# Optimization experiments

Hardware: AMD Instinct MI355X
Metric: run time of the kernel (lower is better)

Reference implementation:

```python
"""Hybrid parallel-head-group backbone for a diffusion / flow-matching generator over latent tokens.

Each of DEPTH layers (macaron, adaLN-modulated, pre-RMSNorm):
  x   <- x + 1/2 * gate1 * SwiGLU_1(mod(rmsnorm(x)))
  x   <- x + gate2 * W_out [ GQA-axial-rope | chunked spatial-gating MLP | differential attention ](mod(rmsnorm(x)) W_in)
  x   <- x + 1/2 * gate3 * SwiGLU_2(mod(rmsnorm(x)))
with (shift, scale, gate) from SiLU(c) for latent tokens and SiLU(c_ctx) for context tokens, through the same per-layer map.
Context tokens are an un-noised prefix sharing all layer weights: they read only context tokens, latent tokens read
all latent tokens plus all context tokens (one softmax), the chunk MLP treats context and latent as separate sequences.

Inputs:  x (BATCH, SEQ, D_MODEL), c (BATCH, D_MODEL), ctx (BATCH, CTX_LEN, D_MODEL), c_ctx (D_MODEL,), stacked per-layer weights.
Output:  final-RMSNorm latent stream (BATCH, SEQ, D_MODEL).
"""
import math
import jax, jax.numpy as jnp
from jax import lax
import numpy as np

D_MODEL = 1024
BATCH = 4
SEQ = 8192
DEPTH = 4

GRID_W = 64
CTX_LEN = 256
BLOCK_Q = 128
CHUNK = 128
ROPE_BASE = 10000.0
EPS = 1e-6

A_HEADS = 6
A_KV_HEADS = 2
A_GROUP = A_HEADS // A_KV_HEADS
A_HEAD_DIM = 64
A_WIDTH = A_HEADS * A_HEAD_DIM
B_GROUPS = 4
B_GROUP_DIM = 64
B_WIDTH = B_GROUPS * B_GROUP_DIM
C_HEADS = 4
C_QK_DIM = 48
C_V_DIM = 2 * C_QK_DIM
C_WIDTH = C_HEADS * C_V_DIM
MIX_WIDTH = A_WIDTH + B_WIDTH + C_WIDTH
IN_SIZES = (A_WIDTH, A_KV_HEADS * A_HEAD_DIM, A_KV_HEADS * A_HEAD_DIM,
            B_WIDTH, B_WIDTH,
            2 * C_HEADS * C_QK_DIM, 2 * C_HEADS * C_QK_DIM, C_WIDTH)
IN_WIDTH = 2304
D_FF = 2816
N_MOD = 9


def rms_norm(x, gain):
    xf = x.astype(jnp.float32)
    y = xf * lax.rsqrt(jnp.mean(xf * xf, axis=-1, keepdims=True) + EPS)
    return (y * gain.astype(jnp.float32)).astype(x.dtype)


def modulate(x, gain, shift, scale):
    return rms_norm(x, gain) * (1 + scale) + shift


def swiglu(h, w_in, w_out):
    gate, up = jnp.split(h @ w_in, 2, axis=-1)
    return (jax.nn.silu(gate) * up) @ w_out


def axial_angles(n, dim):
    """Row / column rotary angles for n grid tokens; each axis gets dim//2 rotary dims."""
    rows = n // GRID_W
    row = jnp.repeat(jnp.arange(rows, dtype=jnp.float32), GRID_W)
    col = jnp.tile(jnp.arange(GRID_W, dtype=jnp.float32), rows)
    half = dim // 2
    freqs = 1.0 / (ROPE_BASE ** (jnp.arange(0, half, 2, dtype=jnp.float32) / half))
    return row[:, None] * freqs, col[:, None] * freqs


def rope_rotate(x, ang):
    m = ang.shape[-1]
    shape = (1, ang.shape[0]) + (1,) * (x.ndim - 3) + (m,)
    cos = jnp.cos(ang).reshape(shape).astype(x.dtype)
    sin = jnp.sin(ang).reshape(shape).astype(x.dtype)
    x1, x2 = x[..., :m], x[..., m:]
    return jnp.concatenate([x1 * cos - x2 * sin, x2 * cos + x1 * sin], axis=-1)


def axial_rope(x, ang_row, ang_col):
    half = x.shape[-1] // 2
    return jnp.concatenate([rope_rotate(x[..., :half], ang_row),
                            rope_rotate(x[..., half:], ang_col)], axis=-1)


def sweep_query_blocks(fn, q):
    """Apply fn to consecutive BLOCK_Q-query blocks of q (B, n, ...) and reassemble."""
    b, n = q.shape[:2]
    qb = jnp.moveaxis(q.reshape((b, n // BLOCK_Q, BLOCK_Q) + q.shape[2:]), 1, 0)
    ob = jnp.moveaxis(lax.map(fn, qb), 0, 1)
    return ob.reshape((b, n) + ob.shape[3:])


def gqa_attend(q, k, v):
    s = jnp.einsum("bqhgd,bkhd->bhgqk", q, k).astype(jnp.float32) * (A_HEAD_DIM ** -0.5)
    p = jax.nn.softmax(s, axis=-1).astype(v.dtype)
    return jnp.einsum("bhgqk,bkhd->bqhgd", p, v)


def diff_attend(q, k, v, lam):
    s = jnp.einsum("bqchd,bkchd->bchqk", q, k).astype(jnp.float32) * (C_QK_DIM ** -0.5)
    p = jax.nn.softmax(s, axis=-1)
    a = (p[:, 0] - lam * p[:, 1]).astype(v.dtype)
    return jnp.einsum("bhqk,bkhe->bqhe", a, v)


def chunk_spatial_gate(u, v, w_s, b_s):
    b, n, _ = v.shape
    vc = v.reshape(b, n // CHUNK, CHUNK, B_GROUPS, B_GROUP_DIM)
    mixed = jnp.einsum("gpq,bnqgc->bnpgc", w_s, vc) + b_s.T[:, :, None]
    return u * mixed.reshape(b, n, B_WIDTH)


def split_heads(p):
    lead = p.shape[:2]
    idx = [int(i) for i in np.cumsum(IN_SIZES)[:-1]]
    qa, ka, va, u, v, qc, kc, vc = jnp.split(p, idx, axis=-1)
    return (qa.reshape(lead + (A_HEADS, A_HEAD_DIM)),
            ka.reshape(lead + (A_KV_HEADS, A_HEAD_DIM)),
            va.reshape(lead + (A_KV_HEADS, A_HEAD_DIM)),
            u, v,
            qc.reshape(lead + (2, C_HEADS, C_QK_DIM)),
            kc.reshape(lead + (2, C_HEADS, C_QK_DIM)),
            vc.reshape(lead + (C_HEADS, C_V_DIM)))


def token_mixing(hx, hc, w_in, w_out, g_q, g_k, g_v, w_s, b_s, lam_vecs, g_sub,
                 layer, ang_a, ang_c, with_ctx_out):
    """Parallel head groups on latent tokens hx (B, n, D) and context tokens hc (B, L, D)."""
    b, n, _ = hx.shape
    L = hc.shape[1]
    qa_x, ka_x, va_x, u_x, v_x, qc_x, kc_x, vc_x = split_heads(hx @ w_in)
    qa_c, ka_c, va_c, u_c, v_c, qc_c, kc_c, vc_c = split_heads(hc @ w_in)

    qa_x = axial_rope(rms_norm(qa_x, g_q), *ang_a)
    ka_x = axial_rope(rms_norm(ka_x, g_k), *ang_a)
    qa_c = rms_norm(qa_c, g_q)
    ka_c = rms_norm(ka_c, g_k)
    ka_all = jnp.concatenate([ka_x, ka_c], axis=1)
    va_all = jnp.concatenate([va_x, va_c], axis=1)
    ya_x = sweep_query_blocks(lambda qb: gqa_attend(qb, ka_all, va_all),
                              qa_x.reshape(b, n, A_KV_HEADS, A_GROUP, A_HEAD_DIM)).reshape(b, n, A_WIDTH)

    yb_x = chunk_spatial_gate(jax.nn.gelu(u_x), rms_norm(jax.nn.gelu(v_x), g_v), w_s, b_s)

    lambda_init = 0.8 - 0.6 * math.exp(-0.3 * layer)
    lv = lam_vecs.astype(jnp.float32)
    lam = jnp.exp(jnp.sum(lv[0] * lv[1])) - jnp.exp(jnp.sum(lv[2] * lv[3])) + lambda_init
    qc_x = axial_rope(qc_x, *ang_c)
    kc_x = axial_rope(kc_x, *ang_c)
    kc_all = jnp.concatenate([kc_x, kc_c], axis=1)
    vc_all = jnp.concatenate([vc_x, vc_c], axis=1)
    yc_x = sweep_query_blocks(lambda qb: diff_attend(qb, kc_all, vc_all, lam), qc_x)
    yc_x = (rms_norm(yc_x, g_sub) * (1.0 - lambda_init)).reshape(b, n, C_WIDTH)

    out_x = jnp.concatenate([ya_x, yb_x, yc_x], axis=-1) @ w_out
    if not with_ctx_out:
        return out_x, None

    ya_c = gqa_attend(qa_c.reshape(b, L, A_KV_HEADS, A_GROUP, A_HEAD_DIM), ka_c, va_c).reshape(b, L, A_WIDTH)
    yb_c = chunk_spatial_gate(jax.nn.gelu(u_c), rms_norm(jax.nn.gelu(v_c), g_v), w_s, b_s)
    yc_c = (rms_norm(diff_attend(qc_c, kc_c, vc_c, lam), g_sub) * (1.0 - lambda_init)).reshape(b, L, C_WIDTH)
    out_c = jnp.concatenate([ya_c, yb_c, yc_c], axis=-1) @ w_out
    return out_x, out_c


def setup_inputs(seed: int = 0) -> dict:
    key = jax.random.key(seed)
    ks = jax.random.split(key, 24)
    f32 = jnp.float32
    nrm = lambda k, shape, s: jax.random.normal(k, shape, f32) * s
    gain = lambda k, shape: 1.0 + 0.05 * jax.random.normal(k, shape, f32)
    return {
        "x": nrm(ks[0], (BATCH, SEQ, D_MODEL), 1.0),
        "c": nrm(ks[1], (BATCH, D_MODEL), 1.0),
        "ctx": nrm(ks[2], (BATCH, CTX_LEN, D_MODEL), 1.0),
        "c_ctx": nrm(ks[3], (D_MODEL,), 1.0),
        "w_mod": nrm(ks[4], (DEPTH, D_MODEL, N_MOD * D_MODEL), 0.5 * D_MODEL ** -0.5),
        "b_mod": nrm(ks[5], (DEPTH, N_MOD * D_MODEL), 0.02),
        "g_ffn1": gain(ks[6], (DEPTH, D_MODEL)),
        "w_ffn1_in": nrm(ks[7], (DEPTH, D_MODEL, 2 * D_FF), D_MODEL ** -0.5),
        "w_ffn1_out": nrm(ks[8], (DEPTH, D_FF, D_MODEL), D_FF ** -0.5),
        "g_mix": gain(ks[9], (DEPTH, D_MODEL)),
        "w_mix_in": nrm(ks[10], (DEPTH, D_MODEL, IN_WIDTH), D_MODEL ** -0.5),
        "w_mix_out": nrm(ks[11], (DEPTH, MIX_WIDTH, D_MODEL), MIX_WIDTH ** -0.5),
        "g_qnorm": gain(ks[12], (DEPTH, A_HEAD_DIM)),
        "g_knorm": gain(ks[13], (DEPTH, A_HEAD_DIM)),
        "g_vnorm": gain(ks[14], (DEPTH, B_WIDTH)),
        "w_spatial": nrm(ks[15], (DEPTH, B_GROUPS, CHUNK, CHUNK), CHUNK ** -0.5),
        "b_spatial": gain(ks[16], (DEPTH, B_GROUPS, CHUNK)),
        "lambda_vecs": nrm(ks[17], (DEPTH, 4, C_QK_DIM), 0.1),
        "g_subln": gain(ks[18], (DEPTH, C_V_DIM)),
        "g_ffn2": gain(ks[19], (DEPTH, D_MODEL)),
        "w_ffn2_in": nrm(ks[20], (DEPTH, D_MODEL, 2 * D_FF), D_MODEL ** -0.5),
        "w_ffn2_out": nrm(ks[21], (DEPTH, D_FF, D_MODEL), D_FF ** -0.5),
        "g_final": gain(ks[22], (D_MODEL,)),
    }


def reference(x, c, ctx, c_ctx, w_mod, b_mod, g_ffn1, w_ffn1_in, w_ffn1_out, g_mix, w_mix_in,
              w_mix_out, g_qnorm, g_knorm, g_vnorm, w_spatial, b_spatial, lambda_vecs, g_subln,
              g_ffn2, w_ffn2_in, w_ffn2_out, g_final):
    n = x.shape[1]
    ang_a = axial_angles(n, A_HEAD_DIM)
    ang_c = axial_angles(n, C_QK_DIM)
    sc = jax.nn.silu(c)
    scc = jax.nn.silu(c_ctx)
    for l in range(DEPTH):
        last = l == DEPTH - 1
        mx = jnp.split((sc @ w_mod[l] + b_mod[l])[:, None, :], N_MOD, axis=-1)
        mc = jnp.split(scc @ w_mod[l] + b_mod[l], N_MOD, axis=-1)
        x = x + 0.5 * mx[2] * swiglu(modulate(x, g_ffn1[l], mx[0], mx[1]), w_ffn1_in[l], w_ffn1_out[l])
        ctx = ctx + 0.5 * mc[2] * swiglu(modulate(ctx, g_ffn1[l], mc[0], mc[1]), w_ffn1_in[l], w_ffn1_out[l])
        yx, yc = token_mixing(modulate(x, g_mix[l], mx[3], mx[4]), modulate(ctx, g_mix[l], mc[3], mc[4]),
                              w_mix_in[l], w_mix_out[l], g_qnorm[l], g_knorm[l], g_vnorm[l],
                              w_spatial[l], b_spatial[l], lambda_vecs[l], g_subln[l],
                              l, ang_a, ang_c, not last)
        x = x + mx[5] * yx
        x = x + 0.5 * mx[8] * swiglu(modulate(x, g_ffn2[l], mx[6], mx[7]), w_ffn2_in[l], w_ffn2_out[l])
        if not last:
            ctx = ctx + mc[5] * yc
            ctx = ctx + 0.5 * mc[8] * swiglu(modulate(ctx, g_ffn2[l], mc[6], mc[7]), w_ffn2_in[l], w_ffn2_out[l])
    return rms_norm(x, g_final)
```

## Files before the change

kernel.hip:

```cpp
#include <hip/hip_runtime.h>
#include <hip/hip_cooperative_groups.h>
#include <cstdio>
#include <cstdint>
namespace cg = cooperative_groups;

#define LAS __attribute__((address_space(3)))
typedef unsigned short bf16_t;
typedef short bf16x8 __attribute__((ext_vector_type(8)));
typedef float f32x4 __attribute__((ext_vector_type(4)));
typedef float f32x2 __attribute__((ext_vector_type(2)));
typedef float f32x16 __attribute__((ext_vector_type(16)));
typedef unsigned u32x4 __attribute__((ext_vector_type(4)));
typedef unsigned u32x2 __attribute__((ext_vector_type(2)));

constexpr int DM = 1024, NB = 4, SEQ = 8192, DEPTH = 4, CTXL = 256, FF = 2816, NMOD = 9;
constexpr int RL = NB * SEQ;
constexpr int RC = NB * CTXL;
constexpr int R = RL + RC;
constexpr int INW = 2304;
constexpr float EPS = 1e-6f;
constexpr float LOG2E = 1.4426950408889634f;
constexpr int NTHREADS = 512, NWAVES = 8;

constexpr size_t MiB = 1u << 20;
// ... 402 lines not shown
#pragma unroll
                    for (int bj = 0; bj < 2; ++bj) { const f32x4 v0 = acc[ai][bj][m][0], v1 = acc[ai][bj][m][1]; u32x4 w;
                        w.x = cvt_pk_bf16(gelu_tanh_f(v0[0]), gelu_tanh_f(v0[1])); w.y = cvt_pk_bf16(gelu_tanh_f(v0[2]), gelu_tanh_f(v0[3]));
                        w.z = cvt_pk_bf16(gelu_tanh_f(v1[0]), gelu_tanh_f(v1[1])); w.w = cvt_pk_bf16(gelu_tanh_f(v1[2]), gelu_tanh_f(v1[3]));
                        *(u32x4*)(rowp + bj * HALF) = w; } }
        } else {
#pragma unroll
            for (int bj = 0; bj < 2; ++bj) {
                const int j = (u.pn - 4) * 256 + 128 * bj + 32 * wc + 8 * fq;
                const int which = j >= 384 ? 1 : 0; const int rem = j - which * 384; const int ch = rem / 48; const int sidx = rem - ch * 48;
                const int blk = sidx >= 24 ? 1 : 0; const int ii = sidx - blk * 24;
                bf16_t* dst = (bf16_t*)(mx + (which ? MX_KC : MX_QC)) + (size_t)ch * R * 48 + sidx;
                const float qs = which ? 1.0f : 0.14433756729740643f * LOG2E;
                float fq4[4];
#pragma unroll
                for (int e = 0; e < 4; ++e) fq4[e] = fast_exp2(-(float)(ii / 2 + e) * (13.287712379549449f / 12.0f)) * 0.15915494309189535f;
#pragma unroll
                for (int ai = 0; ai < 2; ++ai)
#pragma unroll
                    for (int m = 0; m < 4; ++m) {
                        const int row = row0 + ai * HALF + m * 16;
                        f32x4 x0 = acc[ai][bj][m][0] * qs, x1 = acc[ai][bj][m][1] * qs;
                        if (latent) {
                            const int t = row & (SEQ - 1); const float pos = blk ? (float)(t & 63) : (float)(t >> 6);
                            const float a0 = pos * fq4[0], a1 = pos * fq4[1], a2 = pos * fq4[2], a3 = pos * fq4[3];
                            const float c0 = __builtin_amdgcn_cosf(a0), s0 = __builtin_amdgcn_sinf(a0), c1 = __builtin_amdgcn_cosf(a1), s1 = __builtin_amdgcn_sinf(a1);
                            const float c2 = __builtin_amdgcn_cosf(a2), s2 = __builtin_amdgcn_sinf(a2), c3 = __builtin_amdgcn_cosf(a3), s3 = __builtin_amdgcn_sinf(a3);
                            x0 = (f32x4){x0[0] * c0 - x0[1] * s0, x0[1] * c0 + x0[0] * s0, x0[2] * c1 - x0[3] * s1, x0[3] * c1 + x0[2] * s1};
                            x1 = (f32x4){x1[0] * c2 - x1[1] * s2, x1[1] * c2 + x1[0] * s2, x1[2] * c3 - x1[3] * s3, x1[3] * c3 + x1[2] * s3};
                        }
                        u32x4 w; w.x = cvt_pk_bf16(x0[0], x0[1]); w.y = cvt_pk_bf16(x0[2], x0[3]); w.z = cvt_pk_bf16(x1[0], x1[1]); w.w = cvt_pk_bf16(x1[2], x1[3]);
                        *(u32x4*)(dst + (size_t)row * 48) = w;
                        __builtin_amdgcn_sched_barrier(0);
                    }
            }
        }
    }
};
}

struct Args { const float* in[23]; float* out; unsigned char* ws; };
enum { I_X = 0, I_C, I_CTX, I_CCTX, I_WMOD, I_BMOD, I_GFFN1, I_W1IN, I_W1OUT, I_GMIX, I_WMIXIN, I_WMIXOUT, I_GQ, I_GK, I_GV, I_WS, I_BS, I_LAM, I_GSUB, I_GFFN2, I_W2IN, I_W2OUT, I_GFINAL };

__device__ __forceinline__ int ffn_in_src(int n) { const int pn = n >> 8, j = n & 255, bj = j >> 7, jj = j & 127; return bj * FF + pn * 128 + jj; }
__device__ __forceinline__ int mix_in_src(int n) {
    if (n < 512) { const int tile = n >> 8, j = n & 255, bj = j >> 7, wc = (j & 127) >> 5, i = j & 31; const int slot = tile * 4 + wc; return slot * 64 + bj * 32 + (i >> 1) + 16 * (i & 1); }
    if (n < 768) return 640 + (n - 512);
    if (n < 1024) return 896 + (n - 768);
    if (n < 1792) { const int j = n - 1024, which = j >= 384 ? 1 : 0, rem = j - which * 384, ch = rem / 48, sidx = rem - ch * 48, blk = sidx >= 24 ? 1 : 0, ii = sidx - blk * 24;
        return (which ? 1536 : 1152) + ch * 48 + blk * 24 + (ii >> 1) + 12 * (ii & 1); }
    const int v = n - 1792; return v < 128 ? 512 + v : 1920 + (v - 128);
}
template <int MAP>
__device__ __forceinline__ void transpose_item(const float* W, int K, int N, bf16_t* WT, LAS float* scr, int item, int nblk, int lane) {
    const int kb = item / nblk, nb = item % nblk, k0 = 64 * kb, n0 = 32 * nb;
    const bool contig = (MAP == 0) || (MAP == 1) || (n0 >= 512 && n0 < 1024) || (n0 >= 1792);
    if (contig) {
        const int src0 = MAP == 0 ? n0 : (MAP == 1 ? ffn_in_src(n0) : mix_in_src(n0));
        const int c4 = lane & 7; f32x4 v[8];
#pragma unroll
        for (int i = 0; i < 8; ++i) v[i] = *(const f32x4*)(W + (size_t)(k0 + (lane >> 3) + 8 * i) * N + src0 + 4 * c4);
#pragma unroll
        for (int i = 0; i < 8; ++i) { LAS float* d = scr + ((lane >> 3) + 8 * i) * 33 + 4 * c4; d[0] = v[i][0]; d[1] = v[i][1]; d[2] = v[i][2]; d[3] = v[i][3]; }
    } else {
        const int nn = n0 + (lane & 31); const int src = MAP == 0 ? nn : (MAP == 1 ? ffn_in_src(nn) : mix_in_src(nn));
#pragma unroll 8
        for (int i = 0; i < 32; ++i) { const int kk = 2 * i + (lane >> 5); scr[kk * 33 + (lane & 31)] = W[(size_t)(k0 + kk) * N + src]; }
    }
    asm volatile("s_waitcnt lgkmcnt(0)" ::: "memory");
    const int c = lane & 7;
#pragma unroll
    for (int j = 0; j < 4; ++j) { const int n = (lane >> 3) + 8 * j; const LAS float* s = scr + (8 * c) * 33 + n;
        u32x4 o; o.x = cvt_pk_bf16(s[0 * 33], s[1 * 33]); o.y = cvt_pk_bf16(s[2 * 33], s[3 * 33]); o.z = cvt_pk_bf16(s[4 * 33], s[5 * 33]); o.w = cvt_pk_bf16(s[6 * 33], s[7 * 33]);
        *(u32x4*)(WT + (size_t)(n0 + n) * K + k0 + 8 * c) = o; }
    asm volatile("s_waitcnt lgkmcnt(0)" ::: "memory");
}

__device__ __forceinline__ void phase0(const Args& a, LAS unsigned char* lds, int tid, int lane, int wave) {
    const int G = gridDim.x;
    {
        LAS float* sc = (LAS float*)lds;
        LAS float* red = (LAS float*)(lds + 5 * 1024 * 4);
        for (int i = tid; i < 5 * 1024; i += NTHREADS) { const int s = i >> 10, k = i & 1023; const float v = s < 4 ? a.in[I_C][s * 1024 + k] : a.in[I_CCTX][k]; sc[i] = silu_f(v); }
        __syncthreads();
        float* modv = (float*)(a.ws + WS_MODV);
        for (int u = blockIdx.x; u < DEPTH * 72; u += G) {
            const int l = u / 72, n0 = (u % 72) * 128; const int kq = tid >> 7, col = tid & 127;
            const float* W = a.in[I_WMOD] + (size_t)l * 1024 * 9216 + n0 + col;
            float acc[5] = {0.f, 0.f, 0.f, 0.f, 0.f};
#pragma unroll 8
            for (int k = kq; k < 1024; k += 4) { const float w = W[(size_t)k * 9216];
#pragma unroll
                for (int s = 0; s < 5; ++s) acc[s] += sc[s * 1024 + k] * w; }
#pragma unroll
            for (int s = 0; s < 5; ++s) red[(kq * 5 + s) * 128 + col] = acc[s];
            __syncthreads();
            for (int i = tid; i < 5 * 128; i += NTHREADS) { const int s = i >> 7, c = i & 127;
                const float v = red[(0 * 5 + s) * 128 + c] + red[(1 * 5 + s) * 128 + c] + red[(2 * 5 + s) * 128 + c] + red[(3 * 5 + s) * 128 + c];
                modv[((size_t)l * 5 + s) * 9216 + n0 + c] = v + a.in[I_BMOD][(size_t)l * 9216 + n0 + c]; }
            __syncthreads();
        }
    }
    {
        float* xc = (float*)(a.ws + WS_XRES) + (size_t)RL * DM;
        for (int i = blockIdx.x * NTHREADS + tid; i < RC * DM / 4; i += G * NTHREADS) ((f32x4*)xc)[i] = ((const f32x4*)a.in[I_CTX])[i];
    }
    if (blockIdx.x == 0) {
        float* gt = (float*)(a.ws + WS_GTAB);
        for (int i = tid; i < DEPTH * 128; i += NTHREADS) { const int l = i >> 7, isk = (i >> 6) & 1, sidx = i & 63, bj = sidx >> 5, ii = sidx & 31;
            const int tc = 32 * bj + (ii >> 1) + 16 * (ii & 1);
            gt[i] = isk ? a.in[I_GK][l * 64 + tc] : a.in[I_GQ][l * 64 + tc] * (0.125f * LOG2E); }
    }
    __syncthreads();
    {
        LAS float* scr = (LAS float*)(lds + wave * 16384);
        const int gw = blockIdx.x * NWAVES + wave, NGW = G * NWAVES;
        constexpr int I1 = 16 * 176, I2 = 44 * 32, I3 = 16 * 72, I4 = 16 * 32;
        constexpr int PER_LAYER = I1 + I2 + I3 + I4 + I1 + I2;
        for (int it = gw; it < DEPTH * PER_LAYER; it += NGW) {
            const int l = it / PER_LAYER; int r = it % PER_LAYER;
            unsigned char* wl = a.ws + WS_W + (size_t)l * LAYER_W_BYTES;
            if (r < I1) { transpose_item<1>(a.in[I_W1IN] + (size_t)l * 1024 * 5632, 1024, 5632, (bf16_t*)(wl + W_1IN), scr, r, 176, lane); continue; } r -= I1;
            if (r < I2) { transpose_item<0>(a.in[I_W1OUT] + (size_t)l * 2816 * 1024, 2816, 1024, (bf16_t*)(wl + W_1OUT), scr, r, 32, lane); continue; } r -= I2;
            if (r < I3) { transpose_item<2>(a.in[I_WMIXIN] + (size_t)l * 1024 * 2304, 1024, 2304, (bf16_t*)(wl + W_MIX), scr, r, 72, lane); continue; } r -= I3;
            if (r < I4) { transpose_item<0>(a.in[I_WMIXOUT] + (size_t)l * 1024 * 1024, 1024, 1024, (bf16_t*)(wl + W_OUT), scr, r, 32, lane); continue; } r -= I4;
            if (r < I1) { transpose_item<1>(a.in[I_W2IN] + (size_t)l * 1024 * 5632, 1024, 5632, (bf16_t*)(wl + W_2IN), scr, r, 176, lane); continue; } r -= I1;
            transpose_item<0>(a.in[I_W2OUT] + (size_t)l * 2816 * 1024, 2816, 1024, (bf16_t*)(wl + W_2OUT), scr, r, 32, lane);
        }
    }
}

__device__ __forceinline__ void norm_row(const f32x4 (&v)[4], const f32x4 (&gn)[4], const float* sh, bf16_t* hrow, int lane) {
    const float* scl = sh + 1024;
    f32x4 sv[4], cv[4];
#pragma unroll
    for (int j = 0; j < 4; ++j) { sv[j] = *(const f32x4*)(sh + 4 * lane + 256 * j); cv[j] = *(const f32x4*)(scl + 4 * lane + 256 * j); }
    float ss = 0.f;
#pragma unroll
    for (int j = 0; j < 4; ++j) ss += (v[j][0] * v[j][0] + v[j][1] * v[j][1]) + (v[j][2] * v[j][2] + v[j][3] * v[j][3]);
    const float rstd = __builtin_amdgcn_rsqf(wave_sum(ss) * (1.0f / DM) + EPS);
#pragma unroll
    for (int j = 0; j < 4; ++j) {
        const f32x4 y = v[j] * rstd * gn[j] * (cv[j] + 1.0f) + sv[j];
        u32x2 w; w.x = cvt_pk_bf16(y[0], y[1]); w.y = cvt_pk_bf16(y[2], y[3]);
        *(u32x2*)(hrow + 4 * lane + 256 * j) = w;
    }
}
__device__ __forceinline__ void norm_phase(const float* xL, const float* xC, const float* gain, const float* modl  , int ishift, bf16_t* H, int nrows,
                                           const float* part, int nsplit, const float* pgate  , float pscale, float* xCw) {
    const int tid_ = opaque_tid(); const int lane = tid_ & 63, wave = __builtin_amdgcn_readfirstlane(tid_ >> 6);
    const int gw = blockIdx.x * NWAVES + wave, NGW = gridDim.x * NWAVES;
    f32x4 gn[4];
#pragma unroll
    for (int j = 0; j < 4; ++j) gn[j] = *(const f32x4*)(gain + 4 * lane + 256 * j);
    const int nplain = (nsplit > 0 && nrows > RL) ? RL : nrows;
    {
        int row = gw; f32x4 v[4], vn[4];
        if (row < nplain) { const float* xr = row < RL ? xL + (size_t)row * DM : xC + (size_t)(row - RL) * DM;
#pragma unroll
            for (int j = 0; j < 4; ++j) v[j] = *(const f32x4*)(xr + 4 * lane + 256 * j); }
        for (; row < nplain; row += NGW) {
            const int rn = row + NGW;
            if (rn < nplain) { const float* xr = rn < RL ? xL + (size_t)rn * DM : xC + (size_t)(rn - RL) * DM;
#pragma unroll
                for (int j = 0; j < 4; ++j) vn[j] = *(const f32x4*)(xr + 4 * lane + 256 * j); }
            const int s = row < RL ? (row >> 13) : 4;
            norm_row(v, gn, modl + (size_t)s * 9216 + ishift * 1024, H + (size_t)row * DM, lane);
#pragma unroll
            for (int j = 0; j < 4; ++j) v[j] = vn[j];
        }
    }
    if (nsplit > 0) for (int row = RL + gw; row < nrows; row += NGW) {
        f32x4 v[4];
        const float* xr = xC + (size_t)(row - RL) * DM;
#pragma unroll
        for (int j = 0; j < 4; ++j) v[j] = *(const f32x4*)(xr + 4 * lane + 256 * j);
#pragma unroll
        for (int j = 0; j < 4; ++j) {
            f32x4 pv[11];
#pragma unroll
            for (int ks = 0; ks < 11; ++ks) if (ks < nsplit) pv[ks] = *(const f32x4*)(part + ((size_t)ks * RC + (row - RL)) * DM + 4 * lane + 256 * j);
            f32x4 sum = {0.f, 0.f, 0.f, 0.f};
#pragma unroll
            for (int ks = 0; ks < 11; ++ks) if (ks < nsplit) sum += pv[ks];
            v[j] += sum * (*(const f32x4*)(pgate + 4 * lane + 256 * j) * pscale);
            *(f32x4*)(xCw + (size_t)(row - RL) * DM + 4 * lane + 256 * j) = v[j];
        }
        norm_row(v, gn, modl + (size_t)4 * 9216 + ishift * 1024, H + (size_t)row * DM, lane);
    }
}
__device__ __forceinline__ void final_phase(const float* x, const float* gain, float* out) {
    const int tid_ = opaque_tid(); const int lane = tid_ & 63, wave = __builtin_amdgcn_readfirstlane(tid_ >> 6);
    const int gw = blockIdx.x * NWAVES + wave, NGW = gridDim.x * NWAVES;
    f32x4 gn[4];
#pragma unroll
    for (int j = 0; j < 4; ++j) gn[j] = *(const f32x4*)(gain + 4 * lane + 256 * j);
    int row = gw; f32x4 v[4], vn[4];
    if (row < RL) {
#pragma unroll
        for (int j = 0; j < 4; ++j) v[j] = *(const f32x4*)(x + (size_t)row * DM + 4 * lane + 256 * j); }
    for (; row < RL; row += NGW) {
        const int rn = row + NGW;
        if (rn < RL) {
#pragma unroll
            for (int j = 0; j < 4; ++j) vn[j] = *(const f32x4*)(x + (size_t)rn * DM + 4 * lane + 256 * j); }
        float ss = 0.f;
#pragma unroll
        for (int j = 0; j < 4; ++j) ss += (v[j][0] * v[j][0] + v[j][1] * v[j][1]) + (v[j][2] * v[j][2] + v[j][3] * v[j][3]);
        const float rstd = __builtin_amdgcn_rsqf(wave_sum(ss) * (1.0f / DM) + EPS);
#pragma unroll
        for (int j = 0; j < 4; ++j) *(f32x4*)(out + (size_t)row * DM + 4 * lane + 256 * j) = v[j] * rstd * gn[j];
#pragma unroll
        for (int j = 0; j < 4; ++j) v[j] = vn[j];
    }
}

__device__ __forceinline__ int pi16(int t) { return (t & ~12) | ((t & 8) >> 1) | ((t & 4) << 1); }
template <int NS, int DQK, int DV, bool KSH  >
__device__ __forceinline__ void attn_unit(LAS unsigned char* lds, const bf16_t* Qh0, const bf16_t* Kh0, const int sstride  , const bf16_t* Vt  ,
                                          int qrow0, int bidx, int tlo, int thi, bf16_t* Y  , float lam, const float* gsub, float outscale) {
    constexpr int CK = DQK / 8, KS = DQK / 16, NDB = DV / 32;
    constexpr int NKS = KSH ? 1 : NS;
    constexpr int KBYTES = NKS * CK * 1024, VBYTES = 8 * DV * 16, BUFB = KBYTES + VBYTES;
    constexpr int NKW = NKS * CK, NVP = DV * 8;
    constexpr int NKL = (NKW + NWAVES - 1) / NWAVES, NVL = (NVP + NTHREADS - 1) / NTHREADS;
    const int tid = opaque_tid(), lane = tid & 63, r32 = lane & 31, hi = lane >> 5; const int wid = __builtin_amdgcn_readfirstlane(tid >> 6);
    LAS float* wsf = (LAS float*)(lds + 3 * BUFB) + wid * 64;
    int kg[NKL]; int vg[NVL];
#pragma unroll
    for (int i = 0; i < NKL; ++i) { const int cck = wid + i * NWAVES; const int c2 = cck < NKW ? cck : 0; const int c = c2 / CK, ck = c2 % CK; kg[i] = c * sstride + pi16(lane) * DQK + ck * 8; }
#pragma unroll
    for (int i = 0; i < NVL; ++i) { const int idx = tid + i * NTHREADS; const int id2 = idx < NVP ? idx : 0; const int c8 = id2 / DV, d = id2 % DV; vg[i] = d * R + c8 * 8; }
    auto tokbase = [&](int t) -> int { return t < 128 ? bidx * SEQ + 64 * t : RL + bidx * CTXL + 64 * (t - 128); };
#define ATT_DMA(T, BOFF) do { const int tb_ = tokbase(T); \
        _Pragma("unroll") for (int i_ = 0; i_ < NKL; ++i_) if (wid + i_ * NWAVES < NKW) \
            __builtin_amdgcn_global_load_lds((const unsigned*)(Kh0 + (kg[i_] + tb_ * DQK)), (LAS unsigned*)(lds + (BOFF) + (wid + i_ * NWAVES) * 1024), 16, 0, 0); \
        _Pragma("unroll") for (int i_ = 0; i_ < NVL; ++i_) if (wid * 64 + i_ * NTHREADS < NVP) \
            __builtin_amdgcn_global_load_lds((const unsigned*)(Vt + (vg[i_] + tb_)), (LAS unsigned*)(lds + (BOFF) + KBYTES + (wid * 64 + i_ * NTHREADS) * 16), 16, 0, 0); } while (0)
#define ATT_SYNC() do { asm volatile("s_waitcnt vmcnt(0)" ::: "memory"); __syncthreads(); } while (0)
    constexpr bool QLDS = (NS > 1);
    LAS unsigned char* qlds = lds + 3 * BUFB + 2048 + wid * 1024 + lane * 16;
    bf16x8 qr[QLDS ? 1 : NS][QLDS ? 1 : KS];
#pragma unroll
    for (int c = 0; c < NS; ++c)
#pragma unroll
        for (int d0 = 0; d0 < KS; ++d0) {
            const bf16x8 qv = *(const bf16x8*)(Qh0 + (size_t)c * sstride + (size_t)(qrow0 + wid * 32 + r32) * DQK + d0 * 16 + hi * 8);
            if constexpr (QLDS) *(LAS bf16x8*)(qlds + (c * KS + d0) * 8192) = qv; else qr[c][d0] = qv;
        }
    f32x16 o[NS][NDB];
#pragma unroll
    for (int c = 0; c < NS; ++c)
#pragma unroll
        for (int d = 0; d < NDB; ++d)
#pragma unroll
            for (int r = 0; r < 16; ++r) o[c][d][r] = 0.f;
    float mrun[NS], lrun[NS];
#pragma unroll
    for (int c = 0; c < NS; ++c) { mrun[c] = 0.f; lrun[c] = 0.f; }
    f32x16 pA0, pA1, pB0, pB1;
    bf16x8 pa0, pa1, pa2, pa3;
#define ATT_QK(P0, P1, C, BOFF) do { \
        _Pragma("unroll") for (int r_ = 0; r_ < 16; ++r_) { P0[r_] = -mrun[C]; P1[r_] = -mrun[C]; } \
        const LAS unsigned char* kb_ = lds + (BOFF) + (KSH ? 0 : (C)) * CK * 1024 + hi * 1024 + r32 * 16; \
        int zo_ = 0; asm volatile("" : "+v"(zo_));     \
        _Pragma("unroll") for (int d0_ = 0; d0_ < KS; ++d0_) { \
            const bf16x8 ka_ = *(const LAS bf16x8*)(kb_ + d0_ * 2048), kc_ = *(const LAS bf16x8*)(kb_ + d0_ * 2048 + 512); \
            bf16x8 qf_; if constexpr (QLDS) qf_ = *(const LAS bf16x8*)(qlds + zo_ + ((C) * KS + d0_) * 8192); else qf_ = qr[QLDS ? 0 : (C)][QLDS ? 0 : d0_]; \
            P0 = __builtin_amdgcn_mfma_f32_32x32x16_bf16(ka_, qf_, P0, 0, 0, 0); \
            P1 = __builtin_amdgcn_mfma_f32_32x32x16_bf16(kc_, qf_, P1, 0, 0, 0); } } while (0)
#define ATT_MAX(P0, P1, C, FIRST) do { \
        float rm_ = max3f(P0[0], P1[0], P0[1]), rn_ = max3f(P1[1], P0[2], P1[2]); \
        _Pragma("unroll") for (int r_ = 3; r_ < 15; r_ += 2) { rm_ = max3f(rm_, P0[r_], P1[r_]); rn_ = max3f(rn_, P0[r_ + 1], P1[r_ + 1]); } \
        rm_ = max3f(rm_, P0[15], P1[15]); rm_ = max3f(rm_, rn_, rn_); \
        rm_ = xmax32(rm_); \
        const bool first_ = (FIRST); \
        if (first_ || __any(rm_ > 8.0f)) { \
            const float dl_ = first_ ? rm_ : fmaxf(rm_, 0.f); \
            mrun[C] += dl_; \
            _Pragma("unroll") for (int r_ = 0; r_ < 16; ++r_) { P0[r_] -= dl_; P1[r_] -= dl_; } \
            if (!first_) { \
                const float f_ = fast_exp2(-dl_); lrun[C] *= f_; \
                if (hi == 0) wsf[r32] = f_; \
                asm volatile("s_waitcnt lgkmcnt(0)" ::: "memory"); \
                _Pragma("unroll") for (int r_ = 0; r_ < 16; ++r_) { const float fr_ = wsf[crow(r_, hi)]; \
                    _Pragma("unroll") for (int d_ = 0; d_ < NDB; ++d_) o[C][d_][r_] *= fr_; } \
                asm volatile("s_waitcnt lgkmcnt(0)" ::: "memory"); \
            } } } while (0)
#define ATT_EXP(P0, P1, C) do { \
        float ls_ = 0.f; \
        _Pragma("unroll") for (int r_ = 0; r_ < 16; ++r_) { P0[r_] = fast_exp2(P0[r_]); P1[r_] = fast_exp2(P1[r_]); ls_ += P0[r_] + P1[r_]; } \
        lrun[C] += ls_; \
        u32x4 w0_, w1_, w2_, w3_; \
        w0_.x = cvt_pk_bf16(P0[0], P0[1]); w0_.y = cvt_pk_bf16(P0[2], P0[3]); w0_.z = cvt_pk_bf16(P0[4], P0[5]); w0_.w = cvt_pk_bf16(P0[6], P0[7]); \
        w1_.x = cvt_pk_bf16(P0[8], P0[9]); w1_.y = cvt_pk_bf16(P0[10], P0[11]); w1_.z = cvt_pk_bf16(P0[12], P0[13]); w1_.w = cvt_pk_bf16(P0[14], P0[15]); \
        w2_.x = cvt_pk_bf16(P1[0], P1[1]); w2_.y = cvt_pk_bf16(P1[2], P1[3]); w2_.z = cvt_pk_bf16(P1[4], P1[5]); w2_.w = cvt_pk_bf16(P1[6], P1[7]); \
        w3_.x = cvt_pk_bf16(P1[8], P1[9]); w3_.y = cvt_pk_bf16(P1[10], P1[11]); w3_.z = cvt_pk_bf16(P1[12], P1[13]); w3_.w = cvt_pk_bf16(P1[14], P1[15]); \
        pa0 = __builtin_bit_cast(bf16x8, w0_); pa1 = __builtin_bit_cast(bf16x8, w1_); pa2 = __builtin_bit_cast(bf16x8, w2_); pa3 = __builtin_bit_cast(bf16x8, w3_); } while (0)
#define ATT_QKEXP(PN0, PN1, CN, BOFF, PC0, PC1, CC) do { \
        __builtin_amdgcn_iglp_opt(1); \
        _Pragma("unroll") for (int r_ = 0; r_ < 16; ++r_) { PN0[r_] = -mrun[CN]; PN1[r_] = -mrun[CN]; } \
        const LAS unsigned char* kb_ = lds + (BOFF) + (KSH ? 0 : (CN)) * CK * 1024 + hi * 1024 + r32 * 16; \
        float ls_ = 0.f; unsigned w_[16]; \
        _Pragma("unroll") for (int d0_ = 0; d0_ < KS; ++d0_) { \
            int zo_ = 0; asm volatile("" : "+v"(zo_)); \
            const bf16x8 ka_ = *(const LAS bf16x8*)(kb_ + zo_ + d0_ * 2048), kc_ = *(const LAS bf16x8*)(kb_ + zo_ + d0_ * 2048 + 512); \
            bf16x8 qf_; if constexpr (QLDS) qf_ = *(const LAS bf16x8*)(qlds + zo_ + ((CN) * KS + d0_) * 8192); else qf_ = qr[QLDS ? 0 : (CN)][QLDS ? 0 : d0_]; \
            PN0 = __builtin_amdgcn_mfma_f32_32x32x16_bf16(ka_, qf_, PN0, 0, 0, 0); \
            PN1 = __builtin_amdgcn_mfma_f32_32x32x16_bf16(kc_, qf_, PN1, 0, 0, 0); \
            _Pragma("unroll") for (int r_ = ((16 * d0_ / KS) & ~1); r_ < (d0_ == KS - 1 ? 16 : ((16 * (d0_ + 1) / KS) & ~1)); r_ += 2) { \
                PC0[r_] = fast_exp2(PC0[r_]); PC0[r_ + 1] = fast_exp2(PC0[r_ + 1]); PC1[r_] = fast_exp2(PC1[r_]); PC1[r_ + 1] = fast_exp2(PC1[r_ + 1]); \
                ls_ += (PC0[r_] + PC0[r_ + 1]) + (PC1[r_] + PC1[r_ + 1]); \
                w_[r_ >> 1] = cvt_pk_bf16(PC0[r_], PC0[r_ + 1]); w_[8 + (r_ >> 1)] = cvt_pk_bf16(PC1[r_], PC1[r_ + 1]); } } \
        lrun[CC] += ls_; \
        pa0 = __builtin_bit_cast(bf16x8, (u32x4){w_[0], w_[1], w_[2], w_[3]}); pa1 = __builtin_bit_cast(bf16x8, (u32x4){w_[4], w_[5], w_[6], w_[7]}); \
        pa2 = __builtin_bit_cast(bf16x8, (u32x4){w_[8], w_[9], w_[10], w_[11]}); pa3 = __builtin_bit_cast(bf16x8, (u32x4){w_[12], w_[13], w_[14], w_[15]}); } while (0)
#define ATT_PV(C, BOFF) do { \
        const LAS unsigned char* vb_ = lds + (BOFF) + KBYTES + hi * DV * 16 + r32 * 16; \
        _Pragma("unroll") for (int d_ = 0; d_ < NDB; ++d_) { \
            o[C][d_] = __builtin_amdgcn_mfma_f32_32x32x16_bf16(pa0, *(const LAS bf16x8*)(vb_ + 0 * DV * 16 + d_ * 512), o[C][d_], 0, 0, 0); \
            o[C][d_] = __builtin_amdgcn_mfma_f32_32x32x16_bf16(pa1, *(const LAS bf16x8*)(vb_ + 2 * DV * 16 + d_ * 512), o[C][d_], 0, 0, 0); \
            o[C][d_] = __builtin_amdgcn_mfma_f32_32x32x16_bf16(pa2, *(const LAS bf16x8*)(vb_ + 4 * DV * 16 + d_ * 512), o[C][d_], 0, 0, 0); \
            o[C][d_] = __builtin_amdgcn_mfma_f32_32x32x16_bf16(pa3, *(const LAS bf16x8*)(vb_ + 6 * DV * 16 + d_ * 512), o[C][d_], 0, 0, 0); } } while (0)
    ATT_DMA(tlo, 0); ATT_DMA(tlo + 1, BUFB);
    ATT_SYNC();
    int bc = 0, bn = BUFB, bnn = 2 * BUFB;
    ATT_QK(pA0, pA1, 0, bc);
    if constexpr (NS == 1) {
        for (int t = tlo; t < thi; t += 2) {
            if (t + 2 < thi) ATT_DMA(t + 2, bnn);
            ATT_MAX(pA0, pA1, 0, t == tlo);
            ATT_QKEXP(pB0, pB1, 0, bn, pA0, pA1, 0);
            ATT_PV(0, bc);
            ATT_SYNC();
            if (t + 3 < thi) ATT_DMA(t + 3, bc);
            ATT_MAX(pB0, pB1, 0, false);
            ATT_QKEXP(pA0, pA1, 0, bnn, pB0, pB1, 0);
            ATT_PV(0, bn);
            ATT_SYNC();
            const int tmp = bc; bc = bnn; bnn = bn; bn = tmp;
        }
    } else if constexpr (NS == 3) {
        for (int t = tlo; t < thi; t += 2) {
            const bool first = (t == tlo);
            if (t + 2 < thi) ATT_DMA(t + 2, bnn);
            ATT_MAX(pA0, pA1, 0, first); ATT_QKEXP(pB0, pB1, 1, bc, pA0, pA1, 0); ATT_PV(0, bc);
            ATT_MAX(pB0, pB1, 1, first); ATT_QKEXP(pA0, pA1, NS - 1, bc, pB0, pB1, 1); ATT_PV(1, bc);
            ATT_MAX(pA0, pA1, NS - 1, first); ATT_QKEXP(pB0, pB1, 0, bn, pA0, pA1, NS - 1); ATT_PV(NS - 1, bc);
            ATT_SYNC();
            if (t + 3 < thi) ATT_DMA(t + 3, bc);
            ATT_MAX(pB0, pB1, 0, false); ATT_QKEXP(pA0, pA1, 1, bn, pB0, pB1, 0); ATT_PV(0, bn);
            ATT_MAX(pA0, pA1, 1, false); ATT_QKEXP(pB0, pB1, NS - 1, bn, pA0, pA1, 1); ATT_PV(1, bn);
            ATT_MAX(pB0, pB1, NS - 1, false); ATT_QKEXP(pA0, pA1, 0, bnn, pB0, pB1, NS - 1); ATT_PV(NS - 1, bn);
            ATT_SYNC();
            const int tmp = bc; bc = bnn; bnn = bn; bn = tmp;
        }
    } else {
        for (int t = tlo; t < thi; ++t) {
            if (t + 2 < thi) ATT_DMA(t + 2, bnn);
            ATT_MAX(pA0, pA1, 0, t == tlo);
            ATT_QKEXP(pB0, pB1, NS - 1, bc, pA0, pA1, 0);
            ATT_PV(0, bc);
            ATT_MAX(pB0, pB1, NS - 1, t == tlo);
            ATT_QKEXP(pA0, pA1, 0, bn, pB0, pB1, NS - 1);
            ATT_PV(NS - 1, bc);
            ATT_SYNC();
            const int tmp = bc; bc = bn; bn = bnn; bnn = tmp;
        }
    }
#undef ATT_DMA
#undef ATT_SYNC
#undef ATT_QK
#undef ATT_MAX
#undef ATT_EXP
#undef ATT_PV
#undef ATT_QKEXP
    float rl[NS][16];
#pragma unroll
    for (int c = 0; c < NS; ++c) {
        const float lt = xadd32(lrun[c]);
        if (hi == 0) wsf[r32] = fast_rcp(lt);
        asm volatile("s_waitcnt lgkmcnt(0)" ::: "memory");
#pragma unroll
        for (int r = 0; r < 16; ++r) rl[c][r] = wsf[crow(r, hi)];
        asm volatile("s_waitcnt lgkmcnt(0)" ::: "memory");
    }
    constexpr int NOUT = KSH ? NS * DV : DV;
    LAS bf16_t* stg = (LAS bf16_t*)(lds + (QLDS ? 3 * BUFB + 2048 : 0) + wid * (32 * NOUT * 2));
    if constexpr (KSH) {
#pragma unroll
        for (int c = 0; c < NS; ++c)
#pragma unroll
        for (int d = 0; d < NDB; ++d)
#pragma unroll
            for (int r = 0; r < 16; ++r) {
                const float v = o[c][d][r] * rl[c][r];
                stg[crow(r, hi) * NOUT + c * DV + d * 32 + r32] = (bf16_t)(cvt_pk_bf16(v, 0.f) & 0xffffu);
            }
    } else {
        float ss[16];
#pragma unroll
        for (int r = 0; r < 16; ++r) ss[r] = 0.f;
#pragma unroll
        for (int d = 0; d < NDB; ++d)
#pragma unroll
            for (int r = 0; r < 16; ++r) { const float v = o[0][d][r] * rl[0][r] - lam * (o[1][d][r] * rl[1][r]); o[0][d][r] = v; ss[r] += v * v; }
#pragma unroll
        for (int r = 0; r < 16; ++r) {
            ss[r] = sum32(ss[r]);
            ss[r] = __builtin_amdgcn_rsqf(ss[r] * (1.0f / DV) + EPS) * outscale;
        }
#pragma unroll
        for (int d = 0; d < NDB; ++d) {
            const float g = gsub[d * 32 + r32];
#pragma unroll
            for (int r = 0; r < 16; ++r) {
                const float v = o[0][d][r] * ss[r] * g;
                stg[crow(r, hi) * NOUT + d * 32 + r32] = (bf16_t)(cvt_pk_bf16(v, 0.f) & 0xffffu);
            }
        }
    }
    asm volatile("s_waitcnt lgkmcnt(0)" ::: "memory");
    {
        constexpr int CPR = NOUT / 8;
        constexpr int NIT = 32 * CPR / 64;
#pragma unroll
        for (int i = 0; i < NIT; ++i) {
            const int idx = i * 64 + lane; const int row = idx / CPR, ch = idx % CPR;
            const u32x4 v = *(const LAS u32x4*)(stg + row * NOUT + ch * 8);
            *(u32x4*)(Y + (size_t)(qrow0 + wid * 32 + row) * DM + ch * 8) = v;
        }
    }
}

__device__ __forceinline__ void bmix_unit(LAS unsigned char* lds, const bf16_t* U, const bf16_t* VG, const float* gv  , const float* ws  , const float* bs  ,
                                          int ci, int g, bf16_t* Y) {
    const int tid = opaque_tid(), lane = tid & 63, r32 = lane & 31, hi = lane >> 5; const int wid = __builtin_amdgcn_readfirstlane(tid >> 6);
    const int r0 = ci * 128;
    LAS float* rstd = (LAS float*)lds;
    LAS bf16_t* vnT = (LAS bf16_t*)(lds + 512);
    {
        const int q = tid >> 2, part = tid & 3; float ss = 0.f;
        const bf16_t* p = VG + (size_t)(r0 + q) * 256 + part * 64;
#pragma unroll
        for (int i = 0; i < 8; ++i) { const u32x4 w = *(const u32x4*)(p + 8 * i);
#pragma unroll
            for (int e = 0; e < 4; ++e) { const float lo = __uint_as_float(w[e] << 16), hi2 = __uint_as_float(w[e] & 0xffff0000u); ss += lo * lo + hi2 * hi2; } }
        ss += swz_xor<1>(ss); ss += swz_xor<2>(ss);
        if (part == 0) rstd[q] = __builtin_amdgcn_rsqf(ss * (1.0f / 256.0f) + EPS);
    }
    __syncthreads();
#pragma unroll
    for (int i = 0; i < 2; ++i) {
        const int idx = tid + i * NTHREADS; const int q = idx >> 3, c8 = idx & 7;
        const u32x4 w = *(const u32x4*)(VG + (size_t)(r0 + q) * 256 + g * 64 + c8 * 8); const float rs = rstd[q];
#pragma unroll
        for (int e = 0; e < 4; ++e) {
            const float lo = __uint_as_float(w[e] << 16) * rs * gv[g * 64 + c8 * 8 + 2 * e], hi2 = __uint_as_float(w[e] & 0xffff0000u) * rs * gv[g * 64 + c8 * 8 + 2 * e + 1];
            const unsigned pk = cvt_pk_bf16(lo, hi2);
            vnT[(c8 * 8 + 2 * e) * 136 + q] = (bf16_t)(pk & 0xffffu); vnT[(c8 * 8 + 2 * e + 1) * 136 + q] = (bf16_t)(pk >> 16);
        }
    }
    __syncthreads();
    const int pblk = wid & 3, cblk = wid >> 2;
    f32x16 acc;
#pragma unroll
    for (int r = 0; r < 16; ++r) acc[r] = 0.f;
    const float* wrow = ws + ((size_t)g * 128 + pblk * 32 + r32) * 128 + hi * 8;
#pragma unroll
    for (int ks = 0; ks < 8; ++ks) {
        const f32x4 a0 = *(const f32x4*)(wrow + ks * 16), a1 = *(const f32x4*)(wrow + ks * 16 + 4);
        u32x4 aw; aw.x = cvt_pk_bf16(a0[0], a0[1]); aw.y = cvt_pk_bf16(a0[2], a0[3]); aw.z = cvt_pk_bf16(a1[0], a1[1]); aw.w = cvt_pk_bf16(a1[2], a1[3]);
        const bf16x8 bfr = *(const LAS bf16x8*)(vnT + (cblk * 32 + r32) * 136 + ks * 16 + hi * 8);
        acc = __builtin_amdgcn_mfma_f32_32x32x16_bf16(__builtin_bit_cast(bf16x8, aw), bfr, acc, 0, 0, 0);
    }
#pragma unroll
    for (int r = 0; r < 16; ++r) {
        const int p = pblk * 32 + crow(r, hi); const int col = g * 64 + cblk * 32 + r32;
        const float mixed = acc[r] + bs[g * 128 + p];
        const float uu = bf2f(U[(size_t)(r0 + p) * 256 + col]);
        Y[(size_t)(r0 + p) * DM + 384 + col] = (bf16_t)(cvt_pk_bf16(uu * mixed, 0.f) & 0xffffu);
    }
    __syncthreads();
}

__device__ __forceinline__ void mixer_phase(const Args& a, LAS unsigned char* lds, int l, unsigned* ctr) {
    const bool last = (l == DEPTH - 1);
    unsigned char* mx = a.ws + WS_ACT;
    bf16_t* Y = (bf16_t*)(a.ws + WS_H);
    const bf16_t* QA = (const bf16_t*)(mx + MX_QA); const bf16_t* KA = (const bf16_t*)(mx + MX_KA);
    const bf16_t* QC = (const bf16_t*)(mx + MX_QC); const bf16_t* KC = (const bf16_t*)(mx + MX_KC);
    const bf16_t* VT = (const bf16_t*)(mx + MX_VT);
    const int nC = 512, nA = 512, nCc = last ? 0 : 16, nAc = last ? 0 : 16, nB = last ? 1024 : 1056;
    const int total = nC + nA + nCc + nAc + nB;
    const float* lv = a.in[I_LAM] + l * 4 * 48;
    float d1 = 0.f, d2 = 0.f;
    for (int i = 0; i < 48; ++i) { d1 += lv[i] * lv[48 + i]; d2 += lv[96 + i] * lv[144 + i]; }
    const float lam_init = 0.8f - 0.6f * expf(-0.3f * (float)l);
    const float lam = expf(d1) - expf(d2) + lam_init;
    LAS unsigned* sidx = (LAS unsigned*)(lds + LDS_MISC + 64);
    const int nBx = nB >> 3, nCx = last ? 0 : 4, tq = 128 + nCx + nBx;
    int myq = (int)(xb_xcc_id() & 7u), ndead = 0;
    for (;;) {
        if (opaque_tid() == 0) {
            unsigned v = 0xffffffffu;
            while (ndead < 8) { const unsigned w = atomicAdd(ctr + 64 * myq, 1u); if (w < (unsigned)tq) { v = w; break; } myq = (myq + 1) & 7; ++ndead; }
            unsigned g = 0xffffffffu;
            if (v != 0xffffffffu) { const int q = myq; int j = (int)v;
                if (j < 64) g = (unsigned)((2 * q + (j >> 5)) * 32 + (j & 31));
                else if (j < 96) g = (unsigned)(nC + q * 32 + (j - 64));
                else if (j < 128) g = (unsigned)(nC + 256 + q * 32 + (j - 96));
                else { j -= 128;
                    if (j < nCx) { if (j < 2) g = (unsigned)(nC + nA + 2 * q + j); else if (j == 2) g = (unsigned)(nC + nA + nCc + q); else g = (unsigned)(nC + nA + nCc + 8 + q); }
                    else g = (unsigned)(nC + nA + nCc + nAc + q * nBx + (j - nCx)); } }
            *sidx = g;
        }
        __syncthreads();
        const int idx = (int)*sidx;
        __syncthreads();
        if (idx < 0 || idx >= total) break;
        int j = idx;
        if (j < nC) {
            const int b = j >> 7, h = (j >> 5) & 3, qb = j & 31;
            attn_unit<2, 48, 96, false>(lds, QC + (size_t)h * R * 48, KC + (size_t)h * R * 48, 4 * R * 48, VT + (size_t)(128 + h * 96) * R, b * SEQ + qb * 256, b, 0, 132, Y + 640 + h * 96, lam, a.in[I_GSUB] + l * 96, 1.0f - lam_init);
            continue;
        }
        j -= nC;
        if (j < nA) {
            const int pair = j < 256; const int jj = j & 255; const int b = jj >> 6, hkv = (jj >> 5) & 1, qb = jj & 31;
            if (pair) attn_unit<2, 64, 64, true>(lds, QA + (size_t)(hkv * 3) * R * 64, KA + (size_t)hkv * R * 64, R * 64, VT + (size_t)(hkv * 64) * R, b * SEQ + qb * 256, b, 0, 132, Y + hkv * 192, 0.f, nullptr, 1.0f);
            else attn_unit<1, 64, 64, true>(lds, QA + (size_t)(hkv * 3 + 2) * R * 64, KA + (size_t)hkv * R * 64, 0, VT + (size_t)(hkv * 64) * R, b * SEQ + qb * 256, b, 0, 132, Y + hkv * 192 + 128, 0.f, nullptr, 1.0f);
            continue;
        }
        j -= nA;
        if (j < nCc) {
            const int b = j >> 2, h = j & 3;
            attn_unit<2, 48, 96, false>(lds, QC + (size_t)h * R * 48, KC + (size_t)h * R * 48, 4 * R * 48, VT + (size_t)(128 + h * 96) * R, RL + b * CTXL, b, 128, 132, Y + 640 + h * 96, lam, a.in[I_GSUB] + l * 96, 1.0f - lam_init);
            continue;
        }
        j -= nCc;
        if (j < nAc) {
            const int pair = j < 8; const int jj = j & 7; const int b = jj >> 1, hkv = jj & 1;
            if (pair) attn_unit<2, 64, 64, true>(lds, QA + (size_t)(hkv * 3) * R * 64, KA + (size_t)hkv * R * 64, R * 64, VT + (size_t)(hkv * 64) * R, RL + b * CTXL, b, 128, 132, Y + hkv * 192, 0.f, nullptr, 1.0f);
            else attn_unit<1, 64, 64, true>(lds, QA + (size_t)(hkv * 3 + 2) * R * 64, KA + (size_t)hkv * R * 64, 0, VT + (size_t)(hkv * 64) * R, RL + b * CTXL, b, 128, 132, Y + hkv * 192 + 128, 0.f, nullptr, 1.0f);
            continue;
        }
        j -= nAc;
        bmix_unit(lds, (const bf16_t*)(mx + MX_U), (const bf16_t*)(mx + MX_VG), a.in[I_GV] + l * 256, a.in[I_WS] + (size_t)l * 4 * 128 * 128, a.in[I_BS] + l * 4 * 128, j >> 2, j & 3, Y);
    }
}

__global__ void __launch_bounds__(NTHREADS, 2) fwd_megakernel(Args a) {
    extern __shared__ __attribute__((aligned(16))) unsigned char lds_raw[];
    LAS unsigned char* lds = (LAS unsigned char*)lds_raw;
    const int tid = threadIdx.x, lane = tid & 63; const int wave = __builtin_amdgcn_readfirstlane(tid >> 6);
    const int G = gridDim.x, bx = blockIdx.x;
    volatile LAS unsigned* MISC = (volatile LAS unsigned*)(lds + LDS_MISC);
    if (tid < 64) MISC[tid] = 0u;
    __syncthreads();
    unsigned* ctl = (unsigned*)(a.ws + WS_CTL);
    XcdBarrier bar = xcd_barrier_post(ctl + 4096, MISC + 8);
    unsigned* qctr = ctl + 16384;

    phase0(a, lds, tid, lane, wave);
    cg::this_grid().sync();

    float* xres = (float*)(a.ws + WS_XRES);
    bf16_t* H = (bf16_t*)(a.ws + WS_H);
    bf16_t* ACT = (bf16_t*)(a.ws + WS_ACT);
    const float* modv = (const float*)(a.ws + WS_MODV);
    float* part = (float*)(a.ws + WS_PART);
#pragma unroll 1
    for (int l = 0; l < DEPTH; ++l) {
        const bool last = (l == DEPTH - 1);
        const float* modl = modv + (size_t)l * 5 * 9216;
        unsigned char* wl = a.ws + WS_W + (size_t)l * LAYER_W_BYTES;
        const float* xL = (l == 0) ? a.in[I_X] : xres;
        const float* xC = (l == 0) ? a.in[I_CTX] : xres + (size_t)RL * DM;
        norm_phase(xL, xC, a.in[I_GFFN1] + l * DM, modl, 0, H, R, part, l == 0 ? 0 : 11, modl - 5 * 9216 + 4 * 9216 + 8 * 1024, 0.5f, xres + (size_t)RL * DM);
        xcd_barrier(bar);
        { pg8::SchedOne S{(const char*)H, (const char*)(wl + W_1IN), 132, 22, G, bx, (size_t)256 * 1024 * 2, 16}; pg8::EpiUp E{ACT};
          pg8::gemm_phase<pg8::EpiUp, pg8::SchedOne>(lds, 1024, S, E); }
        xcd_barrier(bar);
        { pg8::SchedDown S{(const char*)ACT, (const char*)(wl + W_1OUT), G, bx, (size_t)256 * FF * 2, 44, 4, 11, 4}; pg8::EpiDown E{xL, xres + (size_t)RL * DM, xres, modl + 2 * 1024, 0.5f, part};
          pg8::gemm_phase<pg8::EpiDown, pg8::SchedDown>(lds, FF, S, E); }
        xcd_barrier(bar);
        norm_phase(xres, xres + (size_t)RL * DM, a.in[I_GMIX] + l * DM, modl, 3, H, R, part, 11, modl + 4 * 9216 + 2 * 1024, 0.5f, xres + (size_t)RL * DM);
        xcd_barrier(bar);
        { pg8::SchedMix S{(const char*)H, (const char*)(wl + W_MIX), (const char*)(wl + W_MIX) + (size_t)1792 * 1024 * 2, G, bx, (size_t)256 * 1024 * 2};
          pg8::EpiMix E{a.ws + WS_ACT, (const float*)(a.ws + WS_GTAB) + l * 128, (const float*)(a.ws + WS_GTAB) + l * 128 + 64};
          pg8::gemm_phase<pg8::EpiMix, pg8::SchedMix>(lds, 1024, S, E); }
        xcd_barrier(bar);
        mixer_phase(a, lds, l, qctr + 64 * 8 * l);
        xcd_barrier(bar);
        { pg8::SchedDown S{(const char*)H, (const char*)(wl + W_OUT), G, bx, (size_t)256 * 1024 * 2, 16, last ? 0 : 4, 4, 4}; pg8::EpiDown E{xres, xres + (size_t)RL * DM, xres, modl + 5 * 1024, 1.0f, part};
          pg8::gemm_phase<pg8::EpiDown, pg8::SchedDown>(lds, 1024, S, E); }
        xcd_barrier(bar);
        norm_phase(xres, xres + (size_t)RL * DM, a.in[I_GFFN2] + l * DM, modl, 6, H, last ? RL : R, part, 4, modl + 4 * 9216 + 5 * 1024, 1.0f, xres + (size_t)RL * DM);
        xcd_barrier(bar);
        { pg8::SchedOne S{(const char*)H, (const char*)(wl + W_2IN), last ? 128 : 132, 22, G, bx, (size_t)256 * 1024 * 2, 16}; pg8::EpiUp E{ACT};
          pg8::gemm_phase<pg8::EpiUp, pg8::SchedOne>(lds, 1024, S, E); }
        xcd_barrier(bar);
        { pg8::SchedDown S{(const char*)ACT, (const char*)(wl + W_2OUT), G, bx, (size_t)256 * FF * 2, 44, last ? 0 : 4, 11, 4}; pg8::EpiDown E{xres, xres + (size_t)RL * DM, xres, modl + 8 * 1024, 0.5f, part};
          pg8::gemm_phase<pg8::EpiDown, pg8::SchedDown>(lds, FF, S, E); }
        xcd_barrier(bar);
    }
    final_phase(xres, a.in[I_GFINAL], a.out);
}

extern "C" void kernel_launch(void* const* d_in, const int* in_sizes, int n_in, void* d_out, int out_size, void* d_ws, size_t ws_size, hipStream_t stream) {
    static int grid = 0;
    if (grid == 0) {
        if (n_in != 23 || ws_size < WS_END) { fprintf(stderr, "kernel_launch: n_in %d ws %zu (need %zu)\n", n_in, ws_size, (size_t)WS_END); grid = -1; return; }
        int dev = 0, cus = 0, per_cu = 0;
        hipGetDevice(&dev); hipDeviceGetAttribute(&cus, hipDeviceAttributeMultiprocessorCount, dev);
        hipFuncSetAttribute((const void*)fwd_megakernel, hipFuncAttributeMaxDynamicSharedMemorySize, LDS_BYTES);
        hipOccupancyMaxActiveBlocksPerMultiprocessor(&per_cu, (const void*)fwd_megakernel, NTHREADS, LDS_BYTES);
        (void)hipGetLastError();
        if (per_cu < 1) { fprintf(stderr, "kernel_launch: occupancy query says %d blocks per CU\n", per_cu); per_cu = 1; }
        grid = cus;
    }
    if (grid < 0) return;
    hipMemsetAsync((char*)d_ws + WS_CTL, 0, 1 * MiB, stream);
    Args a{};
    for (int i = 0; i < 23; ++i) a.in[i] = (const float*)d_in[i];
    a.out = (float*)d_out; a.ws = (unsigned char*)d_ws;
    void* args[] = {&a};
    hipError_t e = hipLaunchCooperativeKernel((const void*)fwd_megakernel, dim3(grid), dim3(NTHREADS), args, LDS_BYTES, stream);
    if (e != hipSuccess) fprintf(stderr, "cooperative launch failed: %s (grid %d)\n", hipGetErrorString(e), grid);
}
```

Baseline: 11.50 ms.

## Double-buffer QK fragment loads and replace per-XCD work queues with one global counter

The QK/exp macro now prefetches the next K and Q fragments from LDS one step ahead, so LDS reads overlap the current MFMA pair instead of stalling it. Separately, the mixer phase drops its eight per-XCD queues with work stealing and index remapping, and hands out work items in plain order from a single global atomic counter. The global counter is simpler and keeps all blocks on one ordering, but it gives up XCD locality of K/V in L2 and puts every block's atomic on one address. The prefetch also raises register pressure in an already heavy attention loop.

```diff
diff --git a/kernel.hip b/kernel.hip
--- a/kernel.hip
+++ b/kernel.hip
@@ -728,12 +728,16 @@
         _Pragma("unroll") for (int r_ = 0; r_ < 16; ++r_) { PN0[r_] = -mrun[CN]; PN1[r_] = -mrun[CN]; } \
         const LAS unsigned char* kb_ = lds + (BOFF) + (KSH ? 0 : (CN)) * CK * 1024 + hi * 1024 + r32 * 16; \
         float ls_ = 0.f; unsigned w_[16]; \
+        bf16x8 ka_[2], kc_[2], qf_[2];        \
+        { int zo_ = 0; asm volatile("" : "+v"(zo_)); \
+          ka_[0] = *(const LAS bf16x8*)(kb_ + zo_); kc_[0] = *(const LAS bf16x8*)(kb_ + zo_ + 512); \
+          if constexpr (QLDS) qf_[0] = *(const LAS bf16x8*)(qlds + zo_ + ((CN) * KS) * 8192); else qf_[0] = qr[QLDS ? 0 : (CN)][0]; } \
         _Pragma("unroll") for (int d0_ = 0; d0_ < KS; ++d0_) { \
-            int zo_ = 0; asm volatile("" : "+v"(zo_)); \
-            const bf16x8 ka_ = *(const LAS bf16x8*)(kb_ + zo_ + d0_ * 2048), kc_ = *(const LAS bf16x8*)(kb_ + zo_ + d0_ * 2048 + 512); \
-            bf16x8 qf_; if constexpr (QLDS) qf_ = *(const LAS bf16x8*)(qlds + zo_ + ((CN) * KS + d0_) * 8192); else qf_ = qr[QLDS ? 0 : (CN)][QLDS ? 0 : d0_]; \
-            PN0 = __builtin_amdgcn_mfma_f32_32x32x16_bf16(ka_, qf_, PN0, 0, 0, 0); \
-            PN1 = __builtin_amdgcn_mfma_f32_32x32x16_bf16(kc_, qf_, PN1, 0, 0, 0); \
+            if (d0_ + 1 < KS) { int zo_ = 0; asm volatile("" : "+v"(zo_)); \
+                ka_[(d0_ + 1) & 1] = *(const LAS bf16x8*)(kb_ + zo_ + (d0_ + 1) * 2048); kc_[(d0_ + 1) & 1] = *(const LAS bf16x8*)(kb_ + zo_ + (d0_ + 1) * 2048 + 512); \
+                if constexpr (QLDS) qf_[(d0_ + 1) & 1] = *(const LAS bf16x8*)(qlds + zo_ + ((CN) * KS + d0_ + 1) * 8192); else qf_[(d0_ + 1) & 1] = qr[QLDS ? 0 : (CN)][QLDS ? 0 : (d0_ + 1 < KS ? d0_ + 1 : 0)]; } \
+            PN0 = __builtin_amdgcn_mfma_f32_32x32x16_bf16(ka_[d0_ & 1], qf_[d0_ & 1], PN0, 0, 0, 0); \
+            PN1 = __builtin_amdgcn_mfma_f32_32x32x16_bf16(kc_[d0_ & 1], qf_[d0_ & 1], PN1, 0, 0, 0); \
             _Pragma("unroll") for (int r_ = ((16 * d0_ / KS) & ~1); r_ < (d0_ == KS - 1 ? 16 : ((16 * (d0_ + 1) / KS) & ~1)); r_ += 2) { \
                 PC0[r_] = fast_exp2(PC0[r_]); PC0[r_ + 1] = fast_exp2(PC0[r_ + 1]); PC1[r_] = fast_exp2(PC1[r_]); PC1[r_ + 1] = fast_exp2(PC1[r_ + 1]); \
                 ls_ += (PC0[r_] + PC0[r_ + 1]) + (PC1[r_] + PC1[r_ + 1]); \
@@ -925,26 +929,12 @@
     const float lam_init = 0.8f - 0.6f * expf(-0.3f * (float)l);
     const float lam = expf(d1) - expf(d2) + lam_init;
     LAS unsigned* sidx = (LAS unsigned*)(lds + LDS_MISC + 64);
-    const int nBx = nB >> 3, nCx = last ? 0 : 4, tq = 128 + nCx + nBx;
-    int myq = (int)(xb_xcc_id() & 7u), ndead = 0;
     for (;;) {
-        if (opaque_tid() == 0) {
-            unsigned v = 0xffffffffu;
-            while (ndead < 8) { const unsigned w = atomicAdd(ctr + 64 * myq, 1u); if (w < (unsigned)tq) { v = w; break; } myq = (myq + 1) & 7; ++ndead; }
-            unsigned g = 0xffffffffu;
-            if (v != 0xffffffffu) { const int q = myq; int j = (int)v;
-                if (j < 64) g = (unsigned)((2 * q + (j >> 5)) * 32 + (j & 31));
-                else if (j < 96) g = (unsigned)(nC + q * 32 + (j - 64));
-                else if (j < 128) g = (unsigned)(nC + 256 + q * 32 + (j - 96));
-                else { j -= 128;
-                    if (j < nCx) { if (j < 2) g = (unsigned)(nC + nA + 2 * q + j); else if (j == 2) g = (unsigned)(nC + nA + nCc + q); else g = (unsigned)(nC + nA + nCc + 8 + q); }
-                    else g = (unsigned)(nC + nA + nCc + nAc + q * nBx + (j - nCx)); } }
-            *sidx = g;
-        }
+        if (opaque_tid() == 0) *sidx = atomicAdd(ctr, 1u);
         __syncthreads();
         const int idx = (int)*sidx;
         __syncthreads();
-        if (idx < 0 || idx >= total) break;
+        if (idx >= total) break;
         int j = idx;
         if (j < nC) {
             const int b = j >> 7, h = (j >> 5) & 3, qb = j & 31;
@@ -1017,7 +1007,7 @@
           pg8::EpiMix E{a.ws + WS_ACT, (const float*)(a.ws + WS_GTAB) + l * 128, (const float*)(a.ws + WS_GTAB) + l * 128 + 64};
           pg8::gemm_phase<pg8::EpiMix, pg8::SchedMix>(lds, 1024, S, E); }
         xcd_barrier(bar);
-        mixer_phase(a, lds, l, qctr + 64 * 8 * l);
+        mixer_phase(a, lds, l, qctr + 64 * l);
         xcd_barrier(bar);
         { pg8::SchedDown S{(const char*)H, (const char*)(wl + W_OUT), G, bx, (size_t)256 * 1024 * 2, 16, last ? 0 : 4, 4, 4}; pg8::EpiDown E{xres, xres + (size_t)RL * DM, xres, modl + 5 * 1024, 1.0f, part};
           pg8::gemm_phase<pg8::EpiDown, pg8::SchedDown>(lds, 1024, S, E); }
```

Measured after the change: 11.36 ms. Within noise of the previous version (-1.2%).
